# Kernel optimization log

Measured on AMD Instinct MI355X. Metric: run time of the kernel, lower is better.

Reference implementation:

```python
"""One layer of a hybrid streaming-encoder trunk (post-norm, DeepNorm residual scaling).

Layer (x: (BATCH, SEQ, D_MODEL) float32 -> y: (BATCH, SEQ, D_MODEL)):
  x <- LN1(alpha*x + 1/2 * SwiGLU_1(x))                       macaron half-step FFN
  x <- LN2(alpha*x + W_out [ Retention(x) || SpatialGating(x) ])  parallel head groups
  x <- LN3(alpha*x + 1/2 * SwiGLU_2(x))                       macaron half-step FFN
The token-mixing stage uses ONE input projection whose columns are split into
retention (q, k, v, gate) and gMLP (u, v) head groups, and ONE output projection
over the concatenated group outputs. Both mixers are causal per frame (a frame
reads only itself and earlier frames), which satisfies the chunk-causal rule.
"""
import jax, jax.numpy as jnp
from jax import lax

D_MODEL = 1024
BATCH = 8
SEQ = 8192
DEPTH = 1

CHUNK = 64
MIX_WIDTH = D_MODEL
RET_HEADS = 4
RET_HEAD_DIM = MIX_WIDTH // 8
RET_WIDTH = RET_HEADS * RET_HEAD_DIM
GMLP_GROUPS = 4
GMLP_GROUP_DIM = MIX_WIDTH // 8
GMLP_WIDTH = GMLP_GROUPS * GMLP_GROUP_DIM
GMLP_CHUNK = 128
IN_WIDTH = 4 * RET_WIDTH + 2 * GMLP_WIDTH
D_FF = 2816
ROPE_BASE = 10000.0
LN_EPS = 1e-5
DEEPNORM_ALPHA = (2.0 * DEPTH) ** 0.25
DEEPNORM_BETA = (8.0 * DEPTH) ** -0.25


def layer_norm(x, g, b):
    xf = x.astype(jnp.float32)
    mu = jnp.mean(xf, axis=-1, keepdims=True)
    var = jnp.mean(jnp.square(xf - mu), axis=-1, keepdims=True)
    return ((xf - mu) * lax.rsqrt(var + LN_EPS) * g.astype(jnp.float32) + b.astype(jnp.float32)).astype(x.dtype)


def swiglu_ffn(x, w_in, w_out):
    gate, up = jnp.split(x @ w_in, 2, axis=-1)
    return (jax.nn.silu(gate) * up) @ w_out


def rotary(x, positions):
    d = x.shape[-1]
    inv_freq = ROPE_BASE ** (-jnp.arange(0, d, 2, dtype=jnp.float32) / d)
    ang = positions.astype(jnp.float32)[:, None] * inv_freq[None, :]
    cos = jnp.cos(ang)[None, :, None, :]
    sin = jnp.sin(ang)[None, :, None, :]
    x1, x2 = jnp.split(x.astype(jnp.float32), 2, axis=-1)
    return jnp.concatenate([x1 * cos - x2 * sin, x1 * sin + x2 * cos], axis=-1)


def chunkwise_retention(q, k, v):
    B_, S_, H, dk = q.shape
    dv = v.shape[-1]
    n = S_ // CHUNK
    log_gamma = jnp.log1p(-(2.0 ** (-5.0 - jnp.arange(H, dtype=jnp.float32))))
    idx = jnp.arange(CHUNK, dtype=jnp.float32)
    rel = idx[:, None] - idx[None, :]
    decay_intra = jnp.where(rel[None] >= 0,
                            jnp.exp(jnp.maximum(rel, 0.0)[None] * log_gamma[:, None, None]), 0.0)
    xi = jnp.exp((idx + 1.0)[None, :] * log_gamma[:, None])
    zeta = jnp.exp((CHUNK - 1.0 - idx)[None, :] * log_gamma[:, None])
    gamma_chunk = jnp.exp(CHUNK * log_gamma)

    qc = q.reshape(B_, n, CHUNK, H, dk)
    kc = k.reshape(B_, n, CHUNK, H, dk)
    vc = v.reshape(B_, n, CHUNK, H, dv)

    scores = jnp.einsum('bnihd,bnjhd->bnhij', qc, kc) * decay_intra[None, None]
    intra = jnp.einsum('bnhij,bnjhe->bnihe', scores, vc)

    kv = jnp.einsum('bnjhd,bnjhe->nbhde', kc, vc * zeta.T[None, None, :, :, None])

    def step(state, inp):
        q_i, kv_i = inp
        cross = jnp.einsum('bihd,bhde->bihe', q_i, state)
        return gamma_chunk[None, :, None, None] * state + kv_i, cross

    state0 = jnp.zeros((B_, H, dk, dv), jnp.float32)
    _, cross = lax.scan(step, state0, (jnp.moveaxis(qc, 1, 0), kv))
    cross = jnp.moveaxis(cross, 0, 1) * xi.T[None, None, :, :, None]
    return (intra + cross).reshape(B_, S_, H, dv)


def spatial_gating(u, z, g_v, b_v, w_s, b_s):
    B_, S_, G, c = z.shape
    n = S_ // GMLP_CHUNK
    z = layer_norm(z, g_v, b_v)
    mask = jnp.tril(jnp.ones((GMLP_CHUNK, GMLP_CHUNK), dtype=bool))
    w = jnp.where(mask[None], w_s, 0.0).astype(z.dtype)
    zc = z.reshape(B_, n, GMLP_CHUNK, G, c)
    mixed = jnp.einsum('gts,bnsgc->bntgc', w, zc) + b_s.T.astype(z.dtype)[None, None, :, :, None]
    return u * mixed.reshape(B_, S_, G, c)


def hybrid_mixer(h, w_in, ret_gn_g, ret_gn_b, gmlp_ln_g, gmlp_ln_b, gmlp_w_s, gmlp_b_s, w_out):
    B_, S_, _ = h.shape
    proj = h @ w_in
    q, k, v, g, u, z = jnp.split(
        proj, [RET_WIDTH, 2 * RET_WIDTH, 3 * RET_WIDTH, 4 * RET_WIDTH, 4 * RET_WIDTH + GMLP_WIDTH], axis=-1)

    positions = jnp.arange(S_, dtype=jnp.int32)
    qh = rotary(q.reshape(B_, S_, RET_HEADS, RET_HEAD_DIM), positions)
    kh = rotary(k.reshape(B_, S_, RET_HEADS, RET_HEAD_DIM), positions) * (RET_HEAD_DIM ** -0.5)
    vh = v.reshape(B_, S_, RET_HEADS, RET_HEAD_DIM).astype(jnp.float32)
    ret = chunkwise_retention(qh, kh, vh)
    ret = layer_norm(ret, ret_gn_g, ret_gn_b).astype(h.dtype)
    ret = jax.nn.silu(g) * ret.reshape(B_, S_, RET_WIDTH)

    u = jax.nn.gelu(u, approximate=False).reshape(B_, S_, GMLP_GROUPS, GMLP_GROUP_DIM)
    z = jax.nn.gelu(z, approximate=False).reshape(B_, S_, GMLP_GROUPS, GMLP_GROUP_DIM)
    sg = spatial_gating(u, z, gmlp_ln_g, gmlp_ln_b, gmlp_w_s, gmlp_b_s).reshape(B_, S_, GMLP_WIDTH)

    return jnp.concatenate([ret, sg], axis=-1) @ w_out


def setup_inputs(seed: int = 0) -> dict:
    key = jax.random.key(seed)
    ks = jax.random.split(key, 20)
    f32 = jnp.float32
    nrm = lambda k, shape, s: jax.random.normal(k, shape, f32) * s
    x = nrm(ks[0], (BATCH, SEQ, D_MODEL), 1.0)
    ffn1_w_in = nrm(ks[1], (DEPTH, D_MODEL, 2 * D_FF), D_MODEL ** -0.5)
    ffn1_w_out = nrm(ks[2], (DEPTH, D_FF, D_MODEL), D_FF ** -0.5 * DEEPNORM_BETA)
    ln1_g = 1.0 + nrm(ks[3], (DEPTH, D_MODEL), 0.02)
    ln1_b = nrm(ks[4], (DEPTH, D_MODEL), 0.02)
    mix_w_in = nrm(ks[5], (DEPTH, D_MODEL, IN_WIDTH), D_MODEL ** -0.5)
    mix_w_in = mix_w_in.at[:, :, 2 * RET_WIDTH:3 * RET_WIDTH].multiply(DEEPNORM_BETA)
    ret_gn_g = 1.0 + nrm(ks[6], (DEPTH, RET_HEADS, RET_HEAD_DIM), 0.02)
    ret_gn_b = nrm(ks[7], (DEPTH, RET_HEADS, RET_HEAD_DIM), 0.02)
    gmlp_ln_g = 1.0 + nrm(ks[8], (DEPTH, GMLP_GROUPS, GMLP_GROUP_DIM), 0.02)
    gmlp_ln_b = nrm(ks[9], (DEPTH, GMLP_GROUPS, GMLP_GROUP_DIM), 0.02)
    gmlp_w_s = nrm(ks[10], (DEPTH, GMLP_GROUPS, GMLP_CHUNK, GMLP_CHUNK), GMLP_CHUNK ** -0.5)
    gmlp_b_s = 1.0 + nrm(ks[11], (DEPTH, GMLP_GROUPS, GMLP_CHUNK), 0.02)
    mix_w_out = nrm(ks[12], (DEPTH, MIX_WIDTH, D_MODEL), MIX_WIDTH ** -0.5 * DEEPNORM_BETA)
    ln2_g = 1.0 + nrm(ks[13], (DEPTH, D_MODEL), 0.02)
    ln2_b = nrm(ks[14], (DEPTH, D_MODEL), 0.02)
    ffn2_w_in = nrm(ks[15], (DEPTH, D_MODEL, 2 * D_FF), D_MODEL ** -0.5)
    ffn2_w_out = nrm(ks[16], (DEPTH, D_FF, D_MODEL), D_FF ** -0.5 * DEEPNORM_BETA)
    ln3_g = 1.0 + nrm(ks[17], (DEPTH, D_MODEL), 0.02)
    ln3_b = nrm(ks[18], (DEPTH, D_MODEL), 0.02)
    return {"x": x, "ffn1_w_in": ffn1_w_in, "ffn1_w_out": ffn1_w_out, "ln1_g": ln1_g, "ln1_b": ln1_b,
            "mix_w_in": mix_w_in, "ret_gn_g": ret_gn_g, "ret_gn_b": ret_gn_b,
            "gmlp_ln_g": gmlp_ln_g, "gmlp_ln_b": gmlp_ln_b, "gmlp_w_s": gmlp_w_s, "gmlp_b_s": gmlp_b_s,
            "mix_w_out": mix_w_out, "ln2_g": ln2_g, "ln2_b": ln2_b,
            "ffn2_w_in": ffn2_w_in, "ffn2_w_out": ffn2_w_out, "ln3_g": ln3_g, "ln3_b": ln3_b}


def reference(x, ffn1_w_in, ffn1_w_out, ln1_g, ln1_b, mix_w_in, ret_gn_g, ret_gn_b,
              gmlp_ln_g, gmlp_ln_b, gmlp_w_s, gmlp_b_s, mix_w_out, ln2_g, ln2_b,
              ffn2_w_in, ffn2_w_out, ln3_g, ln3_b):
    for l in range(DEPTH):
        x = layer_norm(DEEPNORM_ALPHA * x + 0.5 * swiglu_ffn(x, ffn1_w_in[l], ffn1_w_out[l]), ln1_g[l], ln1_b[l])
        mix = hybrid_mixer(x, mix_w_in[l], ret_gn_g[l], ret_gn_b[l], gmlp_ln_g[l], gmlp_ln_b[l],
                           gmlp_w_s[l], gmlp_b_s[l], mix_w_out[l])
        x = layer_norm(DEEPNORM_ALPHA * x + mix, ln2_g[l], ln2_b[l])
        x = layer_norm(DEEPNORM_ALPHA * x + 0.5 * swiglu_ffn(x, ffn2_w_in[l], ffn2_w_out[l]), ln3_g[l], ln3_b[l])
    return x
```

## Files before the change

### kernel.hip

```cpp
#include <hip/hip_runtime.h>
#include <hip/hip_cooperative_groups.h>
#include <cstdio>
#include <cstdint>
namespace cg = cooperative_groups;
namespace pg8 {
#define PG8_LAS __attribute__((address_space(3)))
typedef unsigned short bf16_t;
typedef short bf16x8 __attribute__((ext_vector_type(8)));
typedef float f32x4 __attribute__((ext_vector_type(4)));
typedef unsigned u32x4 __attribute__((ext_vector_type(4)));
constexpr int BM = 256, BK = 64, HALF = 128, HTB = HALF * BK * 2  , STAGE_BYTES = 8 * HTB, NXCD = 8, WGM = 8;

__host__ __device__ __forceinline__ int lds_byte(int r, int c) { const int st = (r >> 4) * 2 + (c >> 5), rr = r & 15, cc = c & 31, ob = rr * 64 + cc * 2; return st * 1024 + (ob ^ (((ob >> 9) & 1) << 5)); }
__host__ __device__ __forceinline__ void stage_rc(int b, int& R, int& C) { const int st = b / 1024, sb = b % 1024, swz = sb ^ (((sb >> 9) & 1) << 5); R = (st >> 1) * 16 + swz / 64; C = (st & 1) * 32 + (swz % 64) / 2; }
__host__ __device__ __forceinline__ int perm32(int rho) { const int n = rho >> 4, i = rho & 15; return 8 * (i >> 2) + 4 * n + (i & 3); }

struct Unit { int pm, pn; };
struct Gemm { const bf16_t* A; const bf16_t* Bt; int M, N, K; };

struct StaticOrder {
    int nM, nN, nwg, G, c;
    __host__ __device__ void init(int M, int N, int G_, int c_) { nM = M / BM; nN = N / BM; nwg = nM * nN; G = G_; c = c_; }
    __host__ __device__ bool next(int i, Unit& u) const {
        const long L = (long)i * G + c; if (L >= nwg) return false;
        int wgid = (int)L; { const int q = nwg / NXCD, r = nwg % NXCD, xcd = wgid % NXCD, off = wgid / NXCD; wgid = (xcd < r ? xcd * (q + 1) : r * (q + 1) + (xcd - r) * q) + off; }
        const int nig = WGM * nN, gid = wgid / nig, fm = gid * WGM, gsz = (nM - fm) < WGM ? (nM - fm) : WGM;
        u.pm = fm + ((wgid % nig) % gsz); u.pn = (wgid % nig) / gsz; return true;
    }
    __device__ __forceinline__ void a_ready(const Unit&) const {}
    __device__ __forceinline__ void done(const Unit&) const {}
};
__device__ __forceinline__ unsigned cvt_pk_bf16(float lo, float hi) { unsigned r; asm volatile("v_cvt_pk_bf16_f32 %0, %1, %2" : "=v"(r) : "v"(lo), "v"(hi)); return r; }
typedef float f32x2 __attribute__((ext_vector_type(2)));
__device__ __forceinline__ f32x2 gelu_pk(f32x2 v) {
    const f32x2 av = __builtin_elementwise_abs(v), d = av * 0.2316418882f + 1.0f;
    f32x2 t; t.x = __builtin_amdgcn_rcpf(d.x); t.y = __builtin_amdgcn_rcpf(d.y);
    f32x2 q = t * 0.5307027145f + (-0.7265760135f); q = q * t + 0.7107068705f; q = q * t + (-0.142248368f); q = q * t + 0.127414796f; q = q * t;
    const f32x2 s = (v * v) * (-0.72134752044f);
    f32x2 e; e.x = __builtin_amdgcn_exp2f(s.x); e.y = __builtin_amdgcn_exp2f(s.y);
    const f32x2 m = v * (q * e), r = v - m;
    f32x2 o; o.x = v.x < 0.f ? m.x : r.x; o.y = v.y < 0.f ? m.y : r.y; return o;
}
__device__ __forceinline__ float fast_silu(float g) { return g * __builtin_amdgcn_rcpf(1.0f + __builtin_amdgcn_exp2f(-1.4426950408889634f * g)); }
__device__ __forceinline__ float bf2f(unsigned short b) { return __uint_as_float(((unsigned)b) << 16); }
typedef unsigned u32x2 __attribute__((ext_vector_type(2)));

struct EpiUp {
    static constexpr bool PERM = false, AFTER_DRAIN = false;
    bf16_t* H; int ldh;
    __device__ __forceinline__ void operator()(const f32x4 (&acc)[2][2][4][2], const Unit& u, int wr, int wc, int fr, int fq) const {
        const int row0 = u.pm * BM + wr * 64 + fr, col0 = u.pn * 128 + wc * 32 + 8 * fq;
#pragma unroll
        for (int ai = 0; ai < 2; ++ai)
#pragma unroll
            for (int m = 0; m < 4; ++m) {
                bf16_t* p = H + (size_t)(row0 + ai * HALF + m * 16) * ldh + col0;
                float h[8];
#pragma unroll
                for (int n = 0; n < 2; ++n)
#pragma unroll
                    for (int j = 0; j < 4; ++j) h[n * 4 + j] = fast_silu(acc[ai][0][m][n][j]) * acc[ai][1][m][n][j];
                u32x4 w; w.x = cvt_pk_bf16(h[0], h[1]); w.y = cvt_pk_bf16(h[2], h[3]); w.z = cvt_pk_bf16(h[4], h[5]); w.w = cvt_pk_bf16(h[6], h[7]);
                *(u32x4*)p = w;
            }
    }
};
struct EpiRes {
    static constexpr bool PERM = false, AFTER_DRAIN = false;
    const float* res; float* out; float alpha, scale;
    __device__ __forceinline__ void operator()(const f32x4 (&acc)[2][2][4][2], const Unit& u, int wr, int wc, int fr, int fq) const {
        const int row0 = u.pm * BM + wr * 64 + fr, col0 = u.pn * BM + wc * 32 + 4 * fq;
#pragma unroll
        for (int ai = 0; ai < 2; ++ai)
#pragma unroll
            for (int m = 0; m < 4; ++m) {
                const size_t off = (size_t)(row0 + ai * HALF + m * 16) * 1024 + col0;
                f32x4 r[2][2];
#pragma unroll
                for (int bj = 0; bj < 2; ++bj)
#pragma unroll
                    for (int n = 0; n < 2; ++n) r[bj][n] = *(const f32x4*)(res + off + bj * HALF + n * 16);
#pragma unroll
                for (int bj = 0; bj < 2; ++bj)
#pragma unroll
                    for (int n = 0; n < 2; ++n) *(f32x4*)(out + off + bj * HALF + n * 16) = r[bj][n] * alpha + acc[ai][bj][m][n] * scale;
            }
    }
};
struct EpiIn {
    static constexpr bool PERM = false, AFTER_DRAIN = false;
    bf16_t *Qt, *Kt, *KTz, *VT, *G, *U, *ZT; const float* rope;
    __device__ __forceinline__ void operator()(const f32x4 (&acc)[2][2][4][2], const Unit& u, int wr, int wc, int fr, int fq) const {
        const int sec = u.pn >> 1, half = u.pn & 1;
        const int rowb = u.pm * BM + wr * 64 + fr;
        if (sec <= 1) {
#pragma unroll
            for (int ai = 0; ai < 2; ++ai)
#pragma unroll
                for (int m = 0; m < 4; ++m) {
                    const int row = rowb + ai * HALF + m * 16, ip = row & 255, pos = row & 8191, bb = row >> 13;
                    const int i0 = 16 * wc + 4 * fq;
                    const f32x4 c4 = *(const f32x4*)(rope + (size_t)pos * 64 + i0), s4 = *(const f32x4*)(rope + (size_t)(8192 + pos) * 64 + i0);
#pragma unroll
                    for (int bj = 0; bj < 2; ++bj) {
                        const int head = half * 2 + bj;
                        const float lg = head == 0 ? -0.04580368961312479f : head == 1 ? -0.02272007650008353f : head == 2 ? -0.011315313227834146f : -0.005646563141142063f;
                        const f32x4 x1 = acc[ai][bj][m][0], x2 = acc[ai][bj][m][1];
                        const f32x4 o1 = x1 * c4 - x2 * s4, o2 = x1 * s4 + x2 * c4;
                        if (sec == 0) {
                            const float f = __builtin_amdgcn_exp2f((float)ip * lg);
                            bf16_t* p = Qt + (size_t)row * 512 + head * 128 + i0;
                            u32x2 w1, w2; w1.x = cvt_pk_bf16(o1[0] * f, o1[1] * f); w1.y = cvt_pk_bf16(o1[2] * f, o1[3] * f);
                            w2.x = cvt_pk_bf16(o2[0] * f, o2[1] * f); w2.y = cvt_pk_bf16(o2[2] * f, o2[3] * f);
                            *(u32x2*)p = w1; *(u32x2*)(p + 64) = w2;
                        } else {
                            const float f1 = 0.08838834764831845f * __builtin_amdgcn_exp2f(-(float)ip * lg);
                            const float f2 = 0.08838834764831845f * __builtin_amdgcn_exp2f((float)(255 - ip) * lg);
                            bf16_t* p = Kt + (size_t)row * 512 + head * 128 + i0;
                            u32x2 w1, w2; w1.x = cvt_pk_bf16(o1[0] * f1, o1[1] * f1); w1.y = cvt_pk_bf16(o1[2] * f1, o1[3] * f1);
                            w2.x = cvt_pk_bf16(o2[0] * f1, o2[1] * f1); w2.y = cvt_pk_bf16(o2[2] * f1, o2[3] * f1);
                            *(u32x2*)p = w1; *(u32x2*)(p + 64) = w2;
                            bf16_t* t = KTz + ((size_t)((bb * 4 + head) * 128 + i0)) * 8192 + pos;
#pragma unroll
                            for (int j = 0; j < 4; ++j) {
                                t[(size_t)j * 8192] = (bf16_t)(cvt_pk_bf16(o1[j] * f2, 0.f) & 0xffffu);
                                t[(size_t)(64 + j) * 8192] = (bf16_t)(cvt_pk_bf16(o2[j] * f2, 0.f) & 0xffffu);
                            }
                        }
                    }
                }
        } else if (sec == 2 || sec == 5) {
            bf16_t* T = sec == 2 ? VT : ZT;
#pragma unroll
            for (int ai = 0; ai < 2; ++ai)
#pragma unroll
                for (int m = 0; m < 4; ++m) {
                    const int row = rowb + ai * HALF + m * 16, pos = row & 8191, bb = row >> 13;
#pragma unroll
                    for (int bj = 0; bj < 2; ++bj) {
                        const int grp = half * 2 + bj;
#pragma unroll
                        for (int n = 0; n < 2; ++n) {
                            f32x4 v = acc[ai][bj][m][n];
                            int ch;
                            if (sec == 5) { f32x2 a = gelu_pk((f32x2){v[0], v[1]}), b = gelu_pk((f32x2){v[2], v[3]}); v = (f32x4){a.x, a.y, b.x, b.y}; ch = wc * 32 + 8 * fq + 4 * n; }
                            else ch = wc * 32 + 16 * n + 4 * fq;
                            bf16_t* t = T + ((size_t)((bb * 4 + grp) * 128 + ch)) * 8192 + pos;
#pragma unroll
                            for (int j = 0; j < 4; ++j) t[(size_t)j * 8192] = (bf16_t)(cvt_pk_bf16(v[j], 0.f) & 0xffffu);
                        }
                    }
                }
        } else {
            bf16_t* O = sec == 3 ? G : U;
#pragma unroll
            for (int ai = 0; ai < 2; ++ai)
#pragma unroll
                for (int m = 0; m < 4; ++m) {
                    const int row = rowb + ai * HALF + m * 16;
#pragma unroll
                    for (int bj = 0; bj < 2; ++bj) {
                        f32x4 v0 = acc[ai][bj][m][0], v1 = acc[ai][bj][m][1];
                        if (sec == 3) {
#pragma unroll
                            for (int j = 0; j < 4; ++j) { v0[j] = fast_silu(v0[j]); v1[j] = fast_silu(v1[j]); }
                        } else {
                            f32x2 a = gelu_pk((f32x2){v0[0], v0[1]}), b = gelu_pk((f32x2){v0[2], v0[3]}), c = gelu_pk((f32x2){v1[0], v1[1]}), d = gelu_pk((f32x2){v1[2], v1[3]});
                            v0 = (f32x4){a.x, a.y, b.x, b.y}; v1 = (f32x4){c.x, c.y, d.x, d.y};
                        }
                        u32x4 w; w.x = cvt_pk_bf16(v0[0], v0[1]); w.y = cvt_pk_bf16(v0[2], v0[3]); w.z = cvt_pk_bf16(v1[0], v1[1]); w.w = cvt_pk_bf16(v1[2], v1[3]);
                        *(u32x4*)(O + (size_t)row * 512 + half * 256 + bj * 128 + wc * 32 + 8 * fq) = w;
                    }
                }
        }
    }
};
template <class Epi, class Sched, bool ALIGN_EPI = false, bool SP2 = false>
__device__ __forceinline__ void gemm_phase(PG8_LAS unsigned char* lds, const Gemm g, const Sched& S, const Epi& E) {
    const int tid = threadIdx.x, wid = __builtin_amdgcn_readfirstlane(tid >> 6), lane = tid & 63, wr = wid >> 2, wc = wid & 3, fr = lane & 15, fq = lane >> 4;
    const int K = g.K, nt = K / BK;
    unsigned voffA[2], voffB[2];
#pragma unroll
    for (int i = 0; i < 2; ++i) { int R, C; stage_rc(tid * 16 + i * 8192, R, C); const int Rb = Epi::PERM ? ((R & ~31) + perm32(R & 31)) : R;
        voffA[i] = (unsigned)(R * K + C) * 2u; voffB[i] = (unsigned)(Rb * K + C) * 2u; }
    const size_t kstep = (size_t)(BK * 2);
    const size_t hstep = (size_t)HALF * K * 2;
    const size_t tstep = 2 * hstep;
    const unsigned ldsw = (unsigned)wid * 1024u;
    const int aoff = lds_byte(wr * 64 + fr, fq * 8), boff = lds_byte(wc * 32 + fr, fq * 8);
#define PG8_SA(b, h) (((b) * 2 + (h)) * HTB)
#define PG8_SB(b, h) ((4 + (b) * 2 + (h)) * HTB)
#define PG8_STAGE(bufoff, gbase, voff) do { _Pragma("unroll") for (int _i = 0; _i < 2; ++_i) \
        __builtin_amdgcn_global_load_lds((const unsigned*)((const char*)(gbase) + (voff)[_i]), (PG8_LAS unsigned*)(lds + (bufoff) + ldsw + _i * 8192), 16, 0, 0); } while (0)
#define PG8_LDA(dst, b, h) do { _Pragma("unroll") for (int m = 0; m < 4; ++m) _Pragma("unroll") for (int k = 0; k < 2; ++k) dst[m][k] = *(const PG8_LAS bf16x8*)(lds + PG8_SA(b, h) + aoff + m * 2048 + k * 1024); } while (0)
#define PG8_LDB(dst, b, h) do { _Pragma("unroll") for (int n = 0; n < 2; ++n) _Pragma("unroll") for (int k = 0; k < 2; ++k) dst[n][k] = *(const PG8_LAS bf16x8*)(lds + PG8_SB(b, h) + boff + n * 2048 + k * 1024); } while (0)
#define PG8_MMA(ai, bj, At, Bt) do { __builtin_amdgcn_s_setprio(1); _Pragma("unroll") for (int m = 0; m < 4; ++m) _Pragma("unroll") for (int n = 0; n < 2; ++n) _Pragma("unroll") for (int k = 0; k < 2; ++k) \
        acc[ai][bj][m][n] = __builtin_amdgcn_mfma_f32_16x16x32_bf16(Bt[n][k], At[m][k], acc[ai][bj][m][n], 0, 0, 0); __builtin_amdgcn_s_setprio(0); } while (0)
#define PG8_WAIT_V(n) asm volatile("s_waitcnt vmcnt(" #n ")" ::: "memory")
#define PG8_WAIT_L(n) asm volatile("s_waitcnt lgkmcnt(" #n ")" ::: "memory")
#define PG8_BAR __builtin_amdgcn_s_barrier()
#define PG8_SCHED __builtin_amdgcn_sched_barrier(0)
    Unit cur, nxt; int ui = 0;
    if (!S.next(0, cur)) return;
    f32x4 acc[2][2][4][2];
#pragma unroll
    for (int a = 0; a < 2; ++a)
#pragma unroll
        for (int b = 0; b < 2; ++b)
#pragma unroll
            for (int m = 0; m < 4; ++m)
#pragma unroll
                for (int n = 0; n < 2; ++n) acc[a][b][m][n] = (f32x4){0.f, 0.f, 0.f, 0.f};
    bf16x8 At[4][2], B0[2][2], B1[2][2];
    const char* cA = (const char*)g.A + (size_t)cur.pm * tstep; const char* cB = (const char*)g.Bt + (size_t)cur.pn * tstep;
    S.a_ready(cur);
    if constexpr (SP2) {
        PG8_STAGE(PG8_SB(0, 0), cB, voffB); PG8_STAGE(PG8_SB(0, 1), cB + hstep, voffB); PG8_STAGE(PG8_SA(0, 0), cA, voffA); PG8_STAGE(PG8_SA(0, 1), cA + hstep, voffA);
        if (wr == 1) PG8_BAR;
        PG8_WAIT_V(2); PG8_BAR;
        PG8_STAGE(PG8_SB(1, 0), cB + kstep, voffB); PG8_STAGE(PG8_SA(1, 0), cA + kstep, voffA); PG8_STAGE(PG8_SB(1, 1), cB + hstep + kstep, voffB);
        PG8_WAIT_V(6); PG8_BAR;
    } else {
        PG8_STAGE(PG8_SB(0, 0), cB, voffB); PG8_STAGE(PG8_SA(0, 0), cA, voffA); PG8_STAGE(PG8_SB(0, 1), cB + hstep, voffB); PG8_STAGE(PG8_SA(0, 1), cA + hstep, voffA);
        if (wr == 1) PG8_BAR;
        PG8_WAIT_V(4); PG8_BAR;
        PG8_STAGE(PG8_SB(1, 0), cB + kstep, voffB); PG8_STAGE(PG8_SA(1, 0), cA + kstep, voffA); PG8_STAGE(PG8_SB(1, 1), cB + hstep + kstep, voffB);
        PG8_WAIT_V(6); PG8_BAR;
    }
    for (;;) {
        const bool has_next = S.next(ui + 1, nxt);
        const char* nA = has_next ? (const char*)g.A + (size_t)nxt.pm * tstep : cA; const char* nB = has_next ? (const char*)g.Bt + (size_t)nxt.pn * tstep : cB;
        for (int t = 0; t < nt; t += 2) {
            const bool last = (t == nt - 2);
            const char* a1 = cA + (size_t)(t + 1) * kstep;
            const char* a2 = last ? nA : cA + (size_t)(t + 2) * kstep; const char* b2 = last ? nB : cB + (size_t)(t + 2) * kstep;
            const char* a3 = a2 + kstep; const char* b3 = b2 + kstep;
            if (last && has_next) S.a_ready(nxt);
            if constexpr (SP2) {
            PG8_LDB(B0, 0, 0); PG8_LDB(B1, 0, 1); PG8_SCHED; PG8_LDA(At, 0, 0); PG8_STAGE(PG8_SA(1, 1), a1 + hstep, voffA);
            PG8_WAIT_V(8); PG8_WAIT_L(0); PG8_BAR; PG8_MMA(0, 0, At, B0); PG8_MMA(0, 1, At, B1); PG8_BAR; PG8_SCHED;
            PG8_LDA(At, 0, 1); PG8_STAGE(PG8_SB(0, 0), b2, voffB); PG8_STAGE(PG8_SB(0, 1), b2 + hstep, voffB); PG8_STAGE(PG8_SA(0, 0), a2, voffA);
            PG8_WAIT_V(8); PG8_WAIT_L(0); PG8_BAR; PG8_MMA(1, 0, At, B0); PG8_MMA(1, 1, At, B1); PG8_BAR; PG8_SCHED;
            PG8_LDB(B0, 1, 0); PG8_LDB(B1, 1, 1); PG8_SCHED; PG8_LDA(At, 1, 0); PG8_STAGE(PG8_SA(0, 1), a2 + hstep, voffA);
            PG8_WAIT_V(8); PG8_WAIT_L(0); PG8_BAR; PG8_MMA(0, 0, At, B0); PG8_MMA(0, 1, At, B1); PG8_BAR; PG8_SCHED;
            PG8_LDA(At, 1, 1); PG8_STAGE(PG8_SB(1, 0), b3, voffB); PG8_STAGE(PG8_SB(1, 1), b3 + hstep, voffB); PG8_STAGE(PG8_SA(1, 0), a3, voffA);
            PG8_WAIT_V(8); PG8_WAIT_L(0); PG8_BAR; PG8_MMA(1, 0, At, B0); PG8_MMA(1, 1, At, B1); PG8_BAR; PG8_SCHED;
            } else {
            PG8_LDB(B0, 0, 0); PG8_SCHED; PG8_LDA(At, 0, 0); PG8_STAGE(PG8_SA(1, 1), a1 + hstep, voffA);
            PG8_WAIT_L(8); PG8_BAR; PG8_WAIT_L(0); PG8_MMA(0, 0, At, B0); PG8_BAR; PG8_SCHED;
            PG8_LDB(B1, 0, 1); PG8_STAGE(PG8_SB(0, 0), b2, voffB);
            PG8_BAR; PG8_WAIT_L(0); PG8_MMA(0, 1, At, B1); PG8_BAR;
            PG8_LDA(At, 0, 1); PG8_STAGE(PG8_SA(0, 0), a2, voffA);
            PG8_BAR; PG8_WAIT_L(0); PG8_MMA(1, 0, At, B0); PG8_BAR; PG8_SCHED;
            PG8_STAGE(PG8_SB(0, 1), b2 + hstep, voffB);
            PG8_WAIT_V(6); PG8_BAR; PG8_MMA(1, 1, At, B1); PG8_BAR;
            PG8_LDB(B0, 1, 0); PG8_SCHED; PG8_LDA(At, 1, 0); PG8_STAGE(PG8_SA(0, 1), a2 + hstep, voffA);
            PG8_WAIT_L(8); PG8_BAR; PG8_WAIT_L(0); PG8_MMA(0, 0, At, B0); PG8_BAR; PG8_SCHED;
            PG8_LDB(B1, 1, 1); PG8_STAGE(PG8_SB(1, 0), b3, voffB);
            PG8_BAR; PG8_WAIT_L(0); PG8_MMA(0, 1, At, B1); PG8_BAR;
            PG8_LDA(At, 1, 1); PG8_STAGE(PG8_SA(1, 0), a3, voffA);
            PG8_BAR; PG8_WAIT_L(0); PG8_MMA(1, 0, At, B0); PG8_BAR; PG8_SCHED;
            PG8_STAGE(PG8_SB(1, 1), b3 + hstep, voffB);
            PG8_WAIT_V(6); PG8_BAR; PG8_MMA(1, 1, At, B1); PG8_BAR;
            }
        }
        if constexpr (ALIGN_EPI) { if (wr == 0) PG8_BAR; }
        if constexpr (!Epi::AFTER_DRAIN) { E(acc, cur, wr, wc, fr, fq); S.done(cur); }
        if (!has_next) break;
#pragma unroll
        for (int a = 0; a < 2; ++a)
#pragma unroll
            for (int b = 0; b < 2; ++b)
#pragma unroll
                for (int m = 0; m < 4; ++m)
#pragma unroll
                    for (int n = 0; n < 2; ++n) acc[a][b][m][n] = (f32x4){0.f, 0.f, 0.f, 0.f};
        cur = nxt; cA = nA; cB = nB; ++ui;
        if constexpr (ALIGN_EPI) { if (wr == 1) PG8_BAR; }
    }
    PG8_WAIT_V(0);
    if constexpr (!ALIGN_EPI) { if (wr == 0) PG8_BAR; }
    PG8_BAR;
    if constexpr (Epi::AFTER_DRAIN) { E.fused(acc, cur, wr, wc, fr, fq, lds, wid, lane); S.done(cur); }
#undef PG8_SA
#undef PG8_SB
#undef PG8_STAGE
#undef PG8_LDA
#undef PG8_LDB
#undef PG8_MMA
#undef PG8_WAIT_V
#undef PG8_WAIT_L
#undef PG8_BAR
#undef PG8_SCHED
}
}
constexpr int NWAVES = 8;
constexpr int BATCH = 8, SEQ = 8192, D = 1024, FF = 2816, NUP = 2 * FF, NIN = 3072, MW = 512;
constexpr int M = BATCH * SEQ;
constexpr float LN_EPS = 1e-5f, ALPHA = 1.189207115002721f;
constexpr int RC = 256, NCH = SEQ / RC;
constexpr size_t MiB = 1u << 20;
constexpr size_t WS_W1U = 1 * MiB, WS_W1D = 12 * MiB, WS_WIN = 18 * MiB, WS_WOUT = 24 * MiB, WS_W2U = 26 * MiB, WS_W2D = 37 * MiB;
constexpr size_t WS_TRIL = 43 * MiB, WS_ROPE = 44 * MiB;
constexpr size_t WS_XB = 64 * MiB;
constexpr size_t WS_R = 192 * MiB;
constexpr size_t WS_H = WS_R;
constexpr size_t WS_QT = WS_R, WS_KT = WS_R + 64 * MiB, WS_KTZ = WS_R + 128 * MiB, WS_VT = WS_R + 192 * MiB, WS_G = WS_R + 256 * MiB, WS_U = WS_R + 320 * MiB, WS_ZT = WS_R + 384 * MiB;
constexpr size_t WS_KV = 640 * MiB, WS_ST = 704 * MiB;
constexpr size_t WS_CAT = 768 * MiB, WS_END = 896 * MiB;
static_assert(WS_H + (size_t)M * FF * 2 <= WS_KV && WS_ZT + 64 * MiB <= WS_KV, "ws map");
constexpr int LDS_BYTES = 147456;

#define GAS __attribute__((address_space(1)))
#define LAS __attribute__((address_space(3)))
typedef unsigned short bf16;
typedef unsigned v4u __attribute__((ext_vector_type(4)));
typedef unsigned v2u __attribute__((ext_vector_type(2)));
typedef float f32x4 __attribute__((ext_vector_type(4)));
typedef short bf16x8 __attribute__((ext_vector_type(8)));
using pg8::cvt_pk_bf16; using pg8::bf2f; using pg8::fast_silu;
#define LDS_WAIT() asm volatile("s_waitcnt lgkmcnt(0)" ::: "memory")

__device__ __forceinline__ float wave_sum(float v) {
#pragma unroll
    for (int o = 1; o < 64; o <<= 1) v += __shfl_xor(v, o);
    return v;
}
__device__ __forceinline__ int inv_perm32(int x) { return ((x & 7) >> 2) * 16 + (x >> 3) * 4 + (x & 3); }
__device__ __forceinline__ int phys_up(int c) { const int bj = c / FF, h = c % FF; return (h >> 7) * 256 + bj * 128 + (h & 96) + inv_perm32(h & 31); }
__device__ __forceinline__ int phys_in(int c) {
    const int s = c >> 9, q = c & 511;
    if (s <= 1) { const int hh = q >> 7, dim = q & 127, n = dim >> 6, i = dim & 63; return (s << 9) + (hh << 7) + 32 * (i >> 4) + 16 * n + (i & 15); }
    if (s == 2) return c;
    return (c & ~31) + inv_perm32(c & 31);
}
template <int MAP> __device__ __forceinline__ void p0_transpose_item(const float* W, int K, int N, bf16* WT, LAS float* scr, int item, int lane) {
    const int nblk = N / 32, kb = item / nblk, nb = item % nblk, k0 = 64 * kb, n0 = 32 * nb;
#pragma unroll 8
    for (int i = 0; i < 32; ++i) { const int kk = 2 * i + (lane >> 5); scr[kk * 33 + (lane & 31)] = W[(size_t)(k0 + kk) * N + n0 + (lane & 31)]; }
    LDS_WAIT(); asm volatile("" ::: "memory");
    const int c = lane & 7;
#pragma unroll
    for (int j = 0; j < 4; ++j) { const int n = (lane >> 3) + 8 * j; const LAS float* s = scr + (8 * c) * 33 + n;
        v4u o; o.x = cvt_pk_bf16(s[0 * 33], s[1 * 33]); o.y = cvt_pk_bf16(s[2 * 33], s[3 * 33]); o.z = cvt_pk_bf16(s[4 * 33], s[5 * 33]); o.w = cvt_pk_bf16(s[6 * 33], s[7 * 33]);
        const int col = n0 + n, pr = MAP == 1 ? phys_up(col) : MAP == 2 ? phys_in(col) : col;
        *(GAS v4u*)(WT + (size_t)pr * K + k0 + 8 * c) = o; }
    LDS_WAIT(); asm volatile("" ::: "memory");
}
__device__ __forceinline__ void ln_row(float* row, const float* g, const float* b, bf16* orow, int lane) {
    f32x4* xr = (f32x4*)row + lane;
    f32x4 v[4]; float s = 0.f;
#pragma unroll
    for (int j = 0; j < 4; ++j) { v[j] = xr[64 * j]; s += (v[j].x + v[j].y) + (v[j].z + v[j].w); }
    const float mean = wave_sum(s) * (1.f / D); float s2 = 0.f;
#pragma unroll
    for (int j = 0; j < 4; ++j) { v[j] = v[j] - mean; s2 += (v[j].x * v[j].x + v[j].y * v[j].y) + (v[j].z * v[j].z + v[j].w * v[j].w); }
    const float rstd = 1.f / sqrtf(wave_sum(s2) * (1.f / D) + LN_EPS);
#pragma unroll
    for (int j = 0; j < 4; ++j) {
        const f32x4 gg = ((const f32x4*)g)[lane + 64 * j], bb = ((const f32x4*)b)[lane + 64 * j];
        const f32x4 o = v[j] * rstd * gg + bb;
        xr[64 * j] = o;
        if (orow) { v2u w; w.x = cvt_pk_bf16(o.x, o.y); w.y = cvt_pk_bf16(o.z, o.w); ((v2u*)orow)[lane + 64 * j] = w; }
    }
}
__device__ __forceinline__ void sincos_d(double a, double& sn, double& cs) {
    const double q = __builtin_rint(a * 0.63661977236758134308);
    double r = __builtin_fma(-q, 1.57079632679489655800e+00, a); r = __builtin_fma(-q, 6.12323399573676603587e-17, r);
    const double z = r * r;
    double ps = 1.0 / 6227020800.0; ps = __builtin_fma(ps, -z, 1.0 / 39916800.0); ps = __builtin_fma(ps, -z, 1.0 / 362880.0); ps = __builtin_fma(ps, -z, 1.0 / 5040.0); ps = __builtin_fma(ps, -z, 1.0 / 120.0); ps = __builtin_fma(ps, -z, 1.0 / 6.0); ps = __builtin_fma(ps, -z, 1.0);
    double pc = 1.0 / 87178291200.0; pc = __builtin_fma(pc, -z, 1.0 / 479001600.0); pc = __builtin_fma(pc, -z, 1.0 / 3628800.0); pc = __builtin_fma(pc, -z, 1.0 / 40320.0); pc = __builtin_fma(pc, -z, 1.0 / 720.0); pc = __builtin_fma(pc, -z, 1.0 / 24.0); pc = __builtin_fma(pc, -z, 0.5); pc = __builtin_fma(pc, -z, 1.0);
    const double s0 = r * ps, c0 = pc;
    const int k = ((int)q) & 3;
    sn = (k == 0) ? s0 : (k == 1) ? c0 : (k == 2) ? -s0 : -c0;
    cs = (k == 0) ? c0 : (k == 1) ? -s0 : (k == 2) ? -c0 : s0;
}

struct Args { const float* in[19]; float* out; unsigned char* ws; };

__device__ __forceinline__ void p0_prologue(const Args& a, LAS unsigned char* lds, int gw, int NGW, int wave, int lane) {
    unsigned char* ws = a.ws;
    LAS float* scr = (LAS float*)(lds + wave * 16384);
    constexpr int I_UP = (D / 64) * (NUP / 32), I_DN = (FF / 64) * (D / 32), I_IN = (D / 64) * (NIN / 32), I_OUT = (D / 64) * (D / 32);
    constexpr int NITEMS = 2 * I_UP + 2 * I_DN + I_IN + I_OUT;
    for (int it = gw; it < NITEMS; it += NGW) {
        int r = it;
        if (r < I_UP) { p0_transpose_item<1>(a.in[1], D, NUP, (bf16*)(ws + WS_W1U), scr, r, lane); continue; } r -= I_UP;
        if (r < I_UP) { p0_transpose_item<1>(a.in[15], D, NUP, (bf16*)(ws + WS_W2U), scr, r, lane); continue; } r -= I_UP;
        if (r < I_DN) { p0_transpose_item<0>(a.in[2], FF, D, (bf16*)(ws + WS_W1D), scr, r, lane); continue; } r -= I_DN;
        if (r < I_DN) { p0_transpose_item<0>(a.in[16], FF, D, (bf16*)(ws + WS_W2D), scr, r, lane); continue; } r -= I_DN;
        if (r < I_IN) { p0_transpose_item<2>(a.in[5], D, NIN, (bf16*)(ws + WS_WIN), scr, r, lane); continue; } r -= I_IN;
        p0_transpose_item<0>(a.in[12], D, D, (bf16*)(ws + WS_WOUT), scr, r, lane);
    }
    bf16* XB = (bf16*)(ws + WS_XB);
    for (int m = gw; m < M; m += NGW) {
        const f32x4* xr = (const f32x4*)(a.in[0] + (size_t)m * D) + lane; v2u* o = (v2u*)(XB + (size_t)m * D) + lane;
#pragma unroll
        for (int j = 0; j < 4; ++j) { const f32x4 v = xr[64 * j]; v2u w; w.x = cvt_pk_bf16(v.x, v.y); w.y = cvt_pk_bf16(v.z, v.w); o[64 * j] = w; }
    }
    float* rope = (float*)(ws + WS_ROPE);
    for (int e = gw * 64 + lane; e < SEQ * 64; e += NGW * 64) {
        const int pos = e >> 6, i = e & 63;
        double pw = 1.0, bs = 0.86596432336006535; for (int bit = 0; bit < 6; ++bit) { if ((i >> bit) & 1) pw *= bs; bs *= bs; }
        const float inv = (float)pw;
        const float ang = (float)pos * inv;
        double sn, cs; sincos_d((double)ang, sn, cs);
        rope[e] = (float)cs; rope[SEQ * 64 + e] = (float)sn;
    }
    bf16* TR = (bf16*)(ws + WS_TRIL);
    for (int e = gw * 64 + lane; e < 4 * 128 * 128; e += NGW * 64) { const int t = (e >> 7) & 127, s = e & 127; TR[e] = (bf16)(cvt_pk_bf16(s <= t ? a.in[10][e] : 0.f, 0.f) & 0xffffu); }
}

__device__ __forceinline__ void gmlp_unit(const Args& a, LAS unsigned char* lds, int unit, int tid, int wave, int lane) {
    unsigned char* ws = a.ws;
    const int g = unit & 3, c = (unit >> 2) & 63, b = unit >> 8;
    const bf16* ZT = (const bf16*)(ws + WS_ZT) + (size_t)((b * 4 + g) * 128) * SEQ + c * 128;
    const bf16* TR = (const bf16*)(ws + WS_TRIL) + g * 128 * 128;
    const bf16* U = (const bf16*)(ws + WS_U); bf16* CAT = (bf16*)(ws + WS_CAT);
    LAS float* red = (LAS float*)lds;
    LAS float* stat = (LAS float*)(lds + 4096);
    const int fr = lane & 15, fq = lane >> 4;
    __syncthreads();
    { const int tt = tid & 127, part = tid >> 7; float s = 0.f, s2 = 0.f;
#pragma unroll 8
      for (int ch = part * 32; ch < part * 32 + 32; ++ch) { const float v = bf2f(ZT[(size_t)ch * SEQ + tt]); s += v; s2 += v * v; }
      red[(part * 128 + tt) * 2] = s; red[(part * 128 + tt) * 2 + 1] = s2; }
    __syncthreads();
    if (tid < 128) { float s = 0.f, s2 = 0.f;
#pragma unroll
      for (int p = 0; p < 4; ++p) { s += red[(p * 128 + tid) * 2]; s2 += red[(p * 128 + tid) * 2 + 1]; }
      const float mean = s * (1.f / 128.f); float var = s2 * (1.f / 128.f) - mean * mean; var = var < 0.f ? 0.f : var;
      stat[tid * 2] = mean; stat[tid * 2 + 1] = 1.f / sqrtf(var + LN_EPS); }
    __syncthreads();
    const int ch = 16 * wave + fr; const float lg = a.in[8][g * 128 + ch], lb = a.in[9][g * 128 + ch];
    bf16x8 af[4];
#pragma unroll
    for (int ks = 0; ks < 4; ++ks) {
        const v4u raw = *(const v4u*)(ZT + (size_t)ch * SEQ + 32 * ks + 8 * fq);
        const unsigned rw[4] = {raw.x, raw.y, raw.z, raw.w}; unsigned o[4];
#pragma unroll
        for (int p = 0; p < 4; ++p) { const int s0 = 32 * ks + 8 * fq + 2 * p;
            const float z0 = __uint_as_float(rw[p] << 16), z1 = __uint_as_float(rw[p] & 0xffff0000u);
            const float y0 = (z0 - stat[s0 * 2]) * stat[s0 * 2 + 1] * lg + lb, y1 = (z1 - stat[s0 * 2 + 2]) * stat[s0 * 2 + 3] * lg + lb;
            o[p] = cvt_pk_bf16(y0, y1); }
        const v4u ov = {o[0], o[1], o[2], o[3]}; af[ks] = __builtin_bit_cast(bf16x8, ov);
    }
#pragma unroll 1
    for (int rt = 0; rt < 8; ++rt) {
        f32x4 acc = {0.f, 0.f, 0.f, 0.f};
        const int t = 16 * rt + fr;
#pragma unroll
        for (int ks = 0; ks < 4; ++ks) if (32 * ks <= 16 * rt + 15) {
            const bf16x8 bw = *(const bf16x8*)(TR + t * 128 + 32 * ks + 8 * fq);
            acc = __builtin_amdgcn_mfma_f32_16x16x32_bf16(af[ks], bw, acc, 0, 0, 0);
        }
        const float bs = a.in[11][g * 128 + t];
        const size_t tok = (size_t)b * SEQ + c * 128 + t;
        const v2u uu = *(const v2u*)(U + tok * MW + g * 128 + 16 * wave + 4 * fq);
        const float u0 = __uint_as_float(uu.x << 16), u1 = __uint_as_float(uu.x & 0xffff0000u), u2 = __uint_as_float(uu.y << 16), u3 = __uint_as_float(uu.y & 0xffff0000u);
        v2u w; w.x = cvt_pk_bf16(u0 * (acc[0] + bs), u1 * (acc[1] + bs)); w.y = cvt_pk_bf16(u2 * (acc[2] + bs), u3 * (acc[3] + bs));
        *(v2u*)(CAT + tok * D + 512 + g * 128 + 16 * wave + 4 * fq) = w;
    }
}
__device__ __forceinline__ void r1_unit(const Args& a, int unit, int wave, int lane) {
    unsigned char* ws = a.ws;
    const int n = unit & 31, bh = unit >> 5, fr = lane & 15, fq = lane >> 4;
    const bf16* VT = (const bf16*)(ws + WS_VT) + (size_t)(bh * 128) * SEQ + n * RC;
    const bf16* KT = (const bf16*)(ws + WS_KTZ) + (size_t)(bh * 128) * SEQ + n * RC;
    f32x4 acc[8];
#pragma unroll
    for (int t = 0; t < 8; ++t) acc[t] = (f32x4){0.f, 0.f, 0.f, 0.f};
#pragma unroll 2
    for (int ks = 0; ks < 8; ++ks) {
        const bf16x8 av = *(const bf16x8*)(VT + (size_t)(16 * wave + fr) * SEQ + 32 * ks + 8 * fq);
#pragma unroll
        for (int t = 0; t < 8; ++t) { const bf16x8 bk = *(const bf16x8*)(KT + (size_t)(16 * t + fr) * SEQ + 32 * ks + 8 * fq);
            acc[t] = __builtin_amdgcn_mfma_f32_16x16x32_bf16(av, bk, acc[t], 0, 0, 0); }
    }
    float* KV = (float*)(ws + WS_KV) + (size_t)unit * 16384;
#pragma unroll
    for (int t = 0; t < 8; ++t)
#pragma unroll
        for (int r = 0; r < 4; ++r) KV[(16 * wave + 4 * fq + r) * 128 + 16 * t + fr] = acc[t][r];
}
__device__ __forceinline__ void r3_unit(const Args& a, int bhn, int p16, int lane) {
    unsigned char* ws = a.ws;
    const int n = bhn & 31, bh = bhn >> 5, b = bh >> 2, h = bh & 3, fr = lane & 15, fq = lane >> 4;
    const size_t tok0 = (size_t)b * SEQ + n * RC;
    const bf16* Qt = (const bf16*)(ws + WS_QT) + tok0 * MW + h * 128;
    const bf16* Kt = (const bf16*)(ws + WS_KT) + tok0 * MW + h * 128;
    const bf16* VT = (const bf16*)(ws + WS_VT) + (size_t)(bh * 128) * SEQ + n * RC;
    const bf16* ST = (const bf16*)(ws + WS_ST) + (size_t)bhn * 16384;
    bf16x8 qf[4];
#pragma unroll
    for (int ks = 0; ks < 4; ++ks) qf[ks] = *(const bf16x8*)(Qt + (size_t)(16 * p16 + fr) * MW + 32 * ks + 8 * fq);
    f32x4 o[8];
#pragma unroll
    for (int t = 0; t < 8; ++t) o[t] = (f32x4){0.f, 0.f, 0.f, 0.f};
    if (n > 0) {
#pragma unroll
        for (int t = 0; t < 8; ++t)
#pragma unroll
            for (int ks = 0; ks < 4; ++ks) { const bf16x8 as = *(const bf16x8*)(ST + (16 * t + fr) * 128 + 32 * ks + 8 * fq);
                o[t] = __builtin_amdgcn_mfma_f32_16x16x32_bf16(as, qf[ks], o[t], 0, 0, 0); }
        const float gm = h == 0 ? 0.96875f : h == 1 ? 0.984375f : h == 2 ? 0.9921875f : 0.99609375f;
#pragma unroll
        for (int t = 0; t < 8; ++t) o[t] = o[t] * gm;
    }
    const int nst = (p16 >> 1) + 1;
#pragma unroll 1
    for (int st = 0; st < nst; ++st) {
        const int k0 = 32 * st;
        f32x4 s0 = {0.f, 0.f, 0.f, 0.f}, s1 = {0.f, 0.f, 0.f, 0.f};
#pragma unroll
        for (int ks = 0; ks < 4; ++ks) {
            const bf16x8 a0 = *(const bf16x8*)(Kt + (size_t)(k0 + fr) * MW + 32 * ks + 8 * fq);
            const bf16x8 a1 = *(const bf16x8*)(Kt + (size_t)(k0 + 16 + fr) * MW + 32 * ks + 8 * fq);
            s0 = __builtin_amdgcn_mfma_f32_16x16x32_bf16(a0, qf[ks], s0, 0, 0, 0);
            s1 = __builtin_amdgcn_mfma_f32_16x16x32_bf16(a1, qf[ks], s1, 0, 0, 0);
        }
        if (st == nst - 1) { const int qa = 16 * p16 + fr;
#pragma unroll
            for (int r = 0; r < 4; ++r) { if (k0 + 4 * fq + r > qa) s0[r] = 0.f; if (k0 + 16 + 4 * fq + r > qa) s1[r] = 0.f; } }
        const v4u pv = {cvt_pk_bf16(s0[0], s0[1]), cvt_pk_bf16(s0[2], s0[3]), cvt_pk_bf16(s1[0], s1[1]), cvt_pk_bf16(s1[2], s1[3])};
        const bf16x8 pk = __builtin_bit_cast(bf16x8, pv);
#pragma unroll
        for (int t = 0; t < 8; ++t) {
            const bf16* vp = VT + (size_t)(16 * t + fr) * SEQ + k0 + 4 * fq;
            const v2u lo = *(const v2u*)vp, hi = *(const v2u*)(vp + 16);
            const v4u av = {lo.x, lo.y, hi.x, hi.y};
            o[t] = __builtin_amdgcn_mfma_f32_16x16x32_bf16(__builtin_bit_cast(bf16x8, av), pk, o[t], 0, 0, 0);
        }
    }
    float s = 0.f;
#pragma unroll
    for (int t = 0; t < 8; ++t) s += (o[t][0] + o[t][1]) + (o[t][2] + o[t][3]);
    s += __shfl_xor(s, 16); s += __shfl_xor(s, 32);
    const float mean = s * (1.f / 128.f); float q = 0.f;
#pragma unroll
    for (int t = 0; t < 8; ++t) { o[t] = o[t] - mean; q += (o[t][0] * o[t][0] + o[t][1] * o[t][1]) + (o[t][2] * o[t][2] + o[t][3] * o[t][3]); }
    q += __shfl_xor(q, 16); q += __shfl_xor(q, 32);
    const float rstd = 1.f / sqrtf(q * (1.f / 128.f) + LN_EPS);
    const size_t tok = tok0 + 16 * p16 + fr;
    const bf16* G = (const bf16*)(ws + WS_G) + tok * MW + h * 128; bf16* CAT = (bf16*)(ws + WS_CAT) + tok * D + h * 128;
#pragma unroll
    for (int t = 0; t < 8; ++t) {
        const int dv = 16 * t + 4 * fq;
        const f32x4 gg = *(const f32x4*)(a.in[6] + h * 128 + dv), gb = *(const f32x4*)(a.in[7] + h * 128 + dv);
        const v2u gt = *(const v2u*)(G + dv);
        const float g0 = __uint_as_float(gt.x << 16), g1 = __uint_as_float(gt.x & 0xffff0000u), g2 = __uint_as_float(gt.y << 16), g3 = __uint_as_float(gt.y & 0xffff0000u);
        const f32x4 y = o[t] * rstd * gg + gb;
        v2u w; w.x = cvt_pk_bf16(g0 * y[0], g1 * y[1]); w.y = cvt_pk_bf16(g2 * y[2], g3 * y[3]);
        *(v2u*)(CAT + dv) = w;
    }
}

__global__ void __launch_bounds__(NWAVES * 64, 2) mk_fwd(Args args) {
    extern __shared__ __attribute__((aligned(16))) unsigned char lds_raw[];
    cg::grid_group grid = cg::this_grid();
    LAS unsigned char* lds = (LAS unsigned char*)lds_raw;
    const int tid = threadIdx.x, lane = tid & 63, wave = __builtin_amdgcn_readfirstlane(tid >> 6);
    const int G = gridDim.x, bx = blockIdx.x;
    const int gw = bx * NWAVES + wave, NGW = G * NWAVES;
    unsigned char* ws = args.ws;
    bf16* XB = (bf16*)(ws + WS_XB); bf16* HB = (bf16*)(ws + WS_H); bf16* CAT = (bf16*)(ws + WS_CAT);
    float* out = args.out;
#define GRID_BAR() grid.sync()

    p0_prologue(args, lds, gw, NGW, wave, lane);
    GRID_BAR();
    { pg8::Gemm g{XB, (const bf16*)(ws + WS_W1U), M, NUP, D}; pg8::StaticOrder S; S.init(M, NUP, G, bx); pg8::EpiUp E{HB, FF};
      pg8::gemm_phase<pg8::EpiUp, pg8::StaticOrder, true, true>(lds, g, S, E); }
    GRID_BAR();
    { pg8::Gemm g{HB, (const bf16*)(ws + WS_W1D), M, D, FF}; pg8::StaticOrder S; S.init(M, D, G, bx); pg8::EpiRes E{args.in[0], out, ALPHA, 0.5f};
      pg8::gemm_phase<pg8::EpiRes, pg8::StaticOrder, true, true>(lds, g, S, E); }
    GRID_BAR();
    for (int m = gw; m < M; m += NGW) ln_row(out + (size_t)m * D, args.in[3], args.in[4], XB + (size_t)m * D, lane);
    GRID_BAR();
    { pg8::Gemm g{XB, (const bf16*)(ws + WS_WIN), M, NIN, D}; pg8::StaticOrder S; S.init(M, NIN, G, bx);
      pg8::EpiIn E{(bf16*)(ws + WS_QT), (bf16*)(ws + WS_KT), (bf16*)(ws + WS_KTZ), (bf16*)(ws + WS_VT), (bf16*)(ws + WS_G), (bf16*)(ws + WS_U), (bf16*)(ws + WS_ZT), (const float*)(ws + WS_ROPE)};
      pg8::gemm_phase<pg8::EpiIn, pg8::StaticOrder, true, true>(lds, g, S, E); }
    GRID_BAR();
    for (int u = bx; u < BATCH * 64 * 4; u += G) gmlp_unit(args, lds, u, tid, wave, lane);
    for (int u = bx; u < 32 * NCH; u += G) r1_unit(args, u, wave, lane);
    GRID_BAR();
    { const float* KV = (const float*)(ws + WS_KV); bf16* ST = (bf16*)(ws + WS_ST);
      for (int e = bx * (NWAVES * 64) + tid; e < 32 * 4096; e += G * NWAVES * 64) {
        const int bh = e >> 12, off = (e & 4095) * 4, h = bh & 3;
        const float gc = h == 0 ? 0.0002952562990352836f : h == 1 ? 0.017746279621051256f : h == 2 ? 0.13427659965015967f : 0.36715975489153624f;
        f32x4 s = {0.f, 0.f, 0.f, 0.f};
#pragma unroll 4
        for (int n = 0; n < NCH - 1; ++n) {
            const f32x4 kv = *(const f32x4*)(KV + (size_t)(bh * NCH + n) * 16384 + off);
            s = s * gc + kv;
            v2u w; w.x = cvt_pk_bf16(s.x, s.y); w.y = cvt_pk_bf16(s.z, s.w);
            *(v2u*)(ST + (size_t)(bh * NCH + n + 1) * 16384 + off) = w;
        } } }
    GRID_BAR();
    for (int k = 0; k < 8; ++k) {
        const int g2 = gw, q = g2 & 15, p16 = (k & 1) ? 15 - q : q, bhn = (g2 >> 4) + 128 * k;
        if (NGW == 2048) r3_unit(args, bhn, p16, lane);
    }
    if (NGW != 2048) { for (int u = gw; u < 16384; u += NGW) r3_unit(args, u >> 4, u & 15, lane); }
    GRID_BAR();
    { pg8::Gemm g{CAT, (const bf16*)(ws + WS_WOUT), M, D, D}; pg8::StaticOrder S; S.init(M, D, G, bx); pg8::EpiRes E{out, out, ALPHA, 1.0f};
      pg8::gemm_phase<pg8::EpiRes, pg8::StaticOrder, true, true>(lds, g, S, E); }
    GRID_BAR();
    for (int m = gw; m < M; m += NGW) ln_row(out + (size_t)m * D, args.in[13], args.in[14], XB + (size_t)m * D, lane);
    GRID_BAR();
    { pg8::Gemm g{XB, (const bf16*)(ws + WS_W2U), M, NUP, D}; pg8::StaticOrder S; S.init(M, NUP, G, bx); pg8::EpiUp E{HB, FF};
      pg8::gemm_phase<pg8::EpiUp, pg8::StaticOrder, true, true>(lds, g, S, E); }
    GRID_BAR();
    { pg8::Gemm g{HB, (const bf16*)(ws + WS_W2D), M, D, FF}; pg8::StaticOrder S; S.init(M, D, G, bx); pg8::EpiRes E{out, out, ALPHA, 0.5f};
      pg8::gemm_phase<pg8::EpiRes, pg8::StaticOrder, true, true>(lds, g, S, E); }
    GRID_BAR();
    for (int m = gw; m < M; m += NGW) ln_row(out + (size_t)m * D, args.in[17], args.in[18], nullptr, lane);
}

extern "C" void kernel_launch(void* const* d_in, const int* in_sizes, int n_in, void* d_out, int out_size, void* d_ws, size_t ws_size, hipStream_t stream) {
    static int grid = 0;
    if (grid == 0) {
        if (n_in != 19 || out_size != M * D || ws_size < WS_END) { fprintf(stderr, "kernel_launch: unexpected shapes n_in %d out %d ws %zu\n", n_in, out_size, ws_size); grid = -1; return; }
        int dev = 0, cus = 0, per_cu = 0;
        (void)hipGetDevice(&dev); (void)hipDeviceGetAttribute(&cus, hipDeviceAttributeMultiprocessorCount, dev);
        if (hipFuncSetAttribute((const void*)mk_fwd, hipFuncAttributeMaxDynamicSharedMemorySize, LDS_BYTES) != hipSuccess) { fprintf(stderr, "kernel_launch: hipFuncSetAttribute failed\n"); grid = -1; return; }
        (void)hipOccupancyMaxActiveBlocksPerMultiprocessor(&per_cu, (const void*)mk_fwd, NWAVES * 64, LDS_BYTES);
        if (per_cu < 1) { fprintf(stderr, "kernel_launch: occupancy query says %d\n", per_cu); per_cu = 1; }
        (void)hipGetLastError();
        grid = cus;
    }
    if (grid < 0) return;
    Args a{};
    for (int i = 0; i < 19; ++i) a.in[i] = (const float*)d_in[i];
    a.out = (float*)d_out; a.ws = (unsigned char*)d_ws;
    void* kargs[] = {&a};
    hipError_t e = hipLaunchCooperativeKernel((const void*)mk_fwd, dim3(grid), dim3(NWAVES * 64), kargs, LDS_BYTES, stream);
    if (e != hipSuccess) fprintf(stderr, "cooperative launch failed: %s (grid %d)\n", hipGetErrorString(e), grid);
}
```

Baseline: 3.904 ms.

## Replace cooperative grid.sync with hierarchical per-XCD atomic barrier

Swaps the cooperative-groups grid barrier between phases for a two-level barrier. Blocks first synchronize within their XCD using per-XCD counters, then one leader per XCD synchronizes across XCDs through a top-level generation counter. A memset of the first 16 KiB of workspace is added before each launch to clear the counters, and the first barrier still uses grid.sync so every block has registered. The aim is to cut cross-die atomic traffic and barrier latency. In exchange it adds a memset call, spin-timeout logic, and risks correctness if memory fences or the counter layout misbehave, e.g. the counters overlap the workspace base.

```diff
diff --git a/kernel.hip b/kernel.hip
--- a/kernel.hip
+++ b/kernel.hip
@@ -320,6 +320,74 @@
 typedef short bf16x8 __attribute__((ext_vector_type(8)));
 using pg8::cvt_pk_bf16; using pg8::bf2f; using pg8::fast_silu;
 #define LDS_WAIT() asm volatile("s_waitcnt lgkmcnt(0)" ::: "memory")
+#define XB_TMO      128
+#define XB_XCNT(j)  (256  + 64 * (j))
+#define XB_XSUB(j)  (1280 + 64 * (j))
+#define XB_XGEN(j)  (2304 + 64 * (j))
+#define XB_TOP      3328
+#define XB_TOPGEN   3392
+#define XCD_BAR_WORDS 3456
+#define XB_SPIN_CAP (1u << 22)
+
+__device__ __forceinline__ unsigned xb_ld(unsigned* p)              { return __hip_atomic_load(p, __ATOMIC_RELAXED, __HIP_MEMORY_SCOPE_AGENT); }
+__device__ __forceinline__ unsigned xb_add(unsigned* p, unsigned v) { return __hip_atomic_fetch_add(p, v, __ATOMIC_RELAXED, __HIP_MEMORY_SCOPE_AGENT); }
+__device__ __forceinline__ unsigned xb_xcc_id() { return (unsigned)__builtin_amdgcn_s_getreg((3 << 11) | 20) & 0xFu; }
+#define XB_SPIN(cond, bar) do { unsigned _sp = 0; while (cond) { __builtin_amdgcn_s_sleep(1); \
+    if ((++_sp & 255u) == 0u) { if (xb_ld(&(bar)[XB_TMO])) break; if (_sp > XB_SPIN_CAP) { atomicAdd(&(bar)[XB_TMO], 1u); break; } } } } while (0)
+
+struct XcdBarrier {
+    unsigned* bar; unsigned x;
+    volatile LAS unsigned* st;
+};
+
+__device__ __forceinline__ XcdBarrier xcd_barrier_post(unsigned* bar, volatile LAS unsigned* st) {
+    XcdBarrier b; b.bar = bar; b.x = xb_xcc_id(); b.st = st;
+    if (threadIdx.x == 0) (void)xb_add(&bar[XB_XCNT(b.x)], 1u);
+    return b;
+}
+__device__ __forceinline__ void xcd_barrier_complete(unsigned* bar, unsigned x, unsigned& nloc, unsigned& nx) {
+    const unsigned G = gridDim.x * gridDim.y * gridDim.z;
+    unsigned sum, cnt, mine, sp = 0u;
+    for (;;) {
+        sum = 0u; cnt = 0u; mine = 0u;
+#pragma unroll
+        for (unsigned j = 0; j < 16; ++j) { const unsigned c = xb_ld(&bar[XB_XCNT(j)]); sum += c; cnt += (c > 0u) ? 1u : 0u; mine = (j == x) ? c : mine; }
+        if (sum == G) break;
+        __builtin_amdgcn_s_sleep(1);
+        if ((++sp & 255u) == 0u) { if (xb_ld(&bar[XB_TMO])) break; if (sp > XB_SPIN_CAP) { atomicAdd(&bar[XB_TMO], 1u); break; } }
+    }
+    nloc = mine > 0u ? mine : 1u; nx = cnt > 0u ? cnt : 1u;
+}
+
+__device__ __forceinline__ void xcd_barrier(const XcdBarrier& b) {
+    asm volatile("s_waitcnt vmcnt(0)" ::: "memory");
+    __syncthreads();
+    if (threadIdx.x == 0) {
+        unsigned* bar = b.bar;
+        __builtin_amdgcn_s_waitcnt(0);
+        unsigned nloc = b.st[0], nx = b.st[1];
+        if (nloc == 0u) { xcd_barrier_complete(bar, b.x, nloc, nx); b.st[0] = nloc; b.st[1] = nx; }
+        const unsigned old = xb_add(&bar[XB_XSUB(b.x)], 1u);
+        const unsigned gen = old / nloc;
+        if (old + 1u == (gen + 1u) * nloc) {
+            __builtin_amdgcn_fence(__ATOMIC_RELEASE, "agent");
+            asm volatile("s_waitcnt vmcnt(0)" ::: "memory");
+            const unsigned og = xb_add(&bar[XB_TOP], 1u);
+            const unsigned tg = og / nx;
+            if (og + 1u == (tg + 1u) * nx) xb_add(&bar[XB_TOPGEN], 1u);
+            else XB_SPIN(xb_ld(&bar[XB_TOPGEN]) == tg, bar);
+            __builtin_amdgcn_fence(__ATOMIC_ACQUIRE, "agent");
+            xb_add(&bar[XB_XGEN(b.x)], 1u);
+            asm volatile("s_waitcnt vmcnt(0)" ::: "memory");
+        } else {
+            XB_SPIN(xb_ld(&bar[XB_XGEN(b.x)]) == gen, bar);
+            __builtin_amdgcn_fence(__ATOMIC_ACQUIRE, "agent");
+            asm volatile("s_waitcnt vmcnt(0)" ::: "memory");
+        }
+    }
+    __syncthreads();
+}
+
 
 __device__ __forceinline__ float wave_sum(float v) {
 #pragma unroll
@@ -565,10 +633,13 @@
     unsigned char* ws = args.ws;
     bf16* XB = (bf16*)(ws + WS_XB); bf16* HB = (bf16*)(ws + WS_H); bf16* CAT = (bf16*)(ws + WS_CAT);
     float* out = args.out;
-#define GRID_BAR() grid.sync()
+    { volatile LAS unsigned* z = (volatile LAS unsigned*)(lds + 131072); if (tid < 64) z[tid] = 0u; }
+    __syncthreads();
+    const XcdBarrier xbar = xcd_barrier_post((unsigned*)ws, (volatile LAS unsigned*)(lds + 131072 + 32));
+#define GRID_BAR() xcd_barrier(xbar)
 
     p0_prologue(args, lds, gw, NGW, wave, lane);
-    GRID_BAR();
+    grid.sync();
     { pg8::Gemm g{XB, (const bf16*)(ws + WS_W1U), M, NUP, D}; pg8::StaticOrder S; S.init(M, NUP, G, bx); pg8::EpiUp E{HB, FF};
       pg8::gemm_phase<pg8::EpiUp, pg8::StaticOrder, true, true>(lds, g, S, E); }
     GRID_BAR();
@@ -630,6 +701,7 @@
         grid = cus;
     }
     if (grid < 0) return;
+    if (hipMemsetAsync(d_ws, 0, 16384, stream) != hipSuccess) { fprintf(stderr, "kernel_launch: memset failed\n"); return; }
     Args a{};
     for (int i = 0; i < 19; ++i) a.in[i] = (const float*)d_in[i];
     a.out = (float*)d_out; a.ws = (unsigned char*)d_ws;
```

After: 3.789 ms. 2.9% less time.
